# Optimization experiments

Hardware: AMD Instinct MI355X
Metric: run time of the kernel (lower is better)

## Reference

```python
"""One inference step of a 2-layer interleaved hybrid decoder: layer 0 = gated multi-scale retention (RetNet), layer 1 = gated Mamba-2 SSD mixer. Each layer: x + Mixer(RMSNorm(x)); final RMSNorm. Same weights serve a prompt group and a sample group.

Inputs:
  x_prompt   (BATCH, SEQ, D_MODEL)         positions 0..SEQ-1, fresh sequences (zero initial state)
  x_sample   (DEC_BATCH, DEC_SEQ, D_MODEL)  positions PAST_LEN..PAST_LEN+DEC_SEQ-1
  state_ret  (N_RET_LAYERS, DEC_BATCH, RET_HEADS, RET_DK, RET_DV)   retention recurrent state
  state_ssm  (N_SSM_LAYERS, DEC_BATCH, SSM_HEADS, SSM_DSTATE, SSM_HEADDIM)  SSD state (N x P per head)
  state_conv (N_SSM_LAYERS, DEC_BATCH, SSM_CONV-1, SSM_CONVDIM)  last (width-1) pre-conv x/B/C rows
  followed by the weights.
Output tuple (y_prompt, y_sample, ret_prompt, ret_sample, ssm_prompt, ssm_sample, conv_prompt, conv_sample):
  y_prompt    (BATCH, SEQ, D_MODEL)
  y_sample    (DEC_BATCH, DEC_SEQ, D_MODEL)
  ret_prompt  (N_RET_LAYERS, BATCH, RET_HEADS, RET_DK, RET_DV)
  ret_sample  (N_RET_LAYERS, DEC_BATCH, RET_HEADS, RET_DK, RET_DV)
  ssm_prompt  (N_SSM_LAYERS, BATCH, SSM_HEADS, SSM_DSTATE, SSM_HEADDIM)
  ssm_sample  (N_SSM_LAYERS, DEC_BATCH, SSM_HEADS, SSM_DSTATE, SSM_HEADDIM)
  conv_prompt (N_SSM_LAYERS, BATCH, SSM_CONV-1, SSM_CONVDIM)
  conv_sample (N_SSM_LAYERS, DEC_BATCH, SSM_CONV-1, SSM_CONVDIM)
"""
import math
import jax, jax.numpy as jnp
from jax import lax

D_MODEL = 1024
BATCH = 8
SEQ = 2048
DEPTH = 2
DEC_BATCH = 128
DEC_SEQ = 8
PAST_LEN = 16384

N_MIXERS = 2
N_RET_LAYERS = (DEPTH + 1) // 2
N_SSM_LAYERS = DEPTH // 2
RET_HEADS = 4
RET_DK = D_MODEL // RET_HEADS
RET_DV = 2 * RET_DK
RET_VW = RET_HEADS * RET_DV
RET_IN = 2 * RET_HEADS * RET_DK + 2 * RET_VW
SSM_DINNER = 2 * D_MODEL
SSM_HEADDIM = 64
SSM_HEADS = SSM_DINNER // SSM_HEADDIM
SSM_GROUPS = 8
SSM_DSTATE = 128
SSM_CONV = 4
SSM_CONVDIM = SSM_DINNER + 2 * SSM_GROUPS * SSM_DSTATE
SSM_IN = 2 * SSM_DINNER + 2 * SSM_GROUPS * SSM_DSTATE + SSM_HEADS
CHUNK = 128
ROPE_BASE = 10000.0
EPS = 1e-6


def _rms(x, axis=-1):
    xf = x.astype(jnp.float32)
    return xf * lax.rsqrt(jnp.mean(xf * xf, axis=axis, keepdims=True) + EPS)


def rmsnorm(x, g):
    return (_rms(x) * g.astype(jnp.float32)).astype(x.dtype)


def rope(x, pos):
    half = x.shape[-1] // 2
    freqs = ROPE_BASE ** (-jnp.arange(half, dtype=jnp.float32) / half)
    ang = pos.astype(jnp.float32)[:, None] * freqs[None, :]
    cos = jnp.cos(ang)[None, :, None, :]
    sin = jnp.sin(ang)[None, :, None, :]
    xf = x.astype(jnp.float32)
    x1, x2 = xf[..., :half], xf[..., half:]
    return jnp.concatenate([x1 * cos - x2 * sin, x1 * sin + x2 * cos], axis=-1).astype(x.dtype)


def chunked_linear_recurrence(q, k, v, log_a, s0):
    """Exact chunkwise form of S_t = a_t S_{t-1} + k_t^T v_t, o_t = q_t S_t.
    q, k (B, L, H, dk); v (B, L, H, dv); log_a (B, L, H); s0 (B, H, dk, dv)."""
    b, L, h, dk = q.shape
    dv = v.shape[-1]
    c = CHUNK if L % CHUNK == 0 else L
    n = L // c

    def to_chunks(t):
        return jnp.moveaxis(t.astype(jnp.float32).reshape((b, n, c) + t.shape[2:]), 1, 0)

    qs, ks, vs, las = to_chunks(q), to_chunks(k), to_chunks(v), to_chunks(log_a)
    mask = jnp.tril(jnp.ones((c, c), dtype=bool))

    def step(s, inp):
        qc, kc, vc, lac = inp
        cum = jnp.cumsum(lac, axis=1)
        cum_t = jnp.moveaxis(cum, 1, 2)
        diff = cum_t[..., :, None] - cum_t[..., None, :]
        decay = jnp.exp(jnp.where(mask, diff, -jnp.inf))
        scores = jnp.einsum('bihd,bjhd->bhij', qc, kc) * decay
        intra = jnp.einsum('bhij,bjhe->bihe', scores, vc)
        cross = jnp.einsum('bihd,bhde->bihe', qc, s) * jnp.exp(cum)[..., None]
        tail = jnp.exp(cum[:, -1:, :] - cum)
        s_new = jnp.exp(cum[:, -1, :])[..., None, None] * s + jnp.einsum('bjhd,bjh,bjhe->bhde', kc, tail, vc)
        return s_new, intra + cross

    s_fin, out = lax.scan(step, s0.astype(jnp.float32), (qs, ks, vs, las))
    out = jnp.moveaxis(out, 0, 1).reshape(b, L, h, dv)
    return out.astype(v.dtype), s_fin.astype(s0.dtype)


def retention_layer(h, s0, pos, w_in, head_norm, w_out):
    b, L, _ = h.shape
    proj = h @ w_in
    qk = RET_HEADS * RET_DK
    q = proj[..., :qk].reshape(b, L, RET_HEADS, RET_DK)
    k = proj[..., qk:2 * qk].reshape(b, L, RET_HEADS, RET_DK)
    v = proj[..., 2 * qk:2 * qk + RET_VW].reshape(b, L, RET_HEADS, RET_DV)
    gate = proj[..., 2 * qk + RET_VW:]
    q = rope(q, pos)
    k = rope(k, pos) * (RET_DK ** -0.5)
    log_gamma = jnp.log(1.0 - 2.0 ** (-5.0 - jnp.arange(RET_HEADS, dtype=jnp.float32)))
    log_a = jnp.broadcast_to(log_gamma, (b, L, RET_HEADS))
    o, s_new = chunked_linear_recurrence(q, k, v, log_a, s0)
    o = (_rms(o).reshape(b, L, RET_VW) * head_norm.astype(jnp.float32)).astype(h.dtype)
    return (o * jax.nn.silu(gate)) @ w_out, s_new


def trunk(x, ret_states, ssm_states, conv_states, pos, ret_norm, ret_w_in, ret_head_norm, ret_w_out,
          ssm_norm, ssm_w_in, ssm_conv_w, ssm_conv_b, ssm_dt_bias, ssm_a_log, ssm_d, ssm_gate_norm,
          ssm_w_out, final_norm):
    h = x
    ret_new, ssm_new, conv_new = [], [], []
    for i in range(DEPTH):
        j = i // N_MIXERS
        if i % N_MIXERS == 0:
            out, s = retention_layer(rmsnorm(h, ret_norm[j]), ret_states[j], pos,
                                     ret_w_in[j], ret_head_norm[j], ret_w_out[j])
            ret_new.append(s)
        else:
            out, s, cv = ssd_layer_full(rmsnorm(h, ssm_norm[j]), ssm_states[j], conv_states[j],
                                        ssm_w_in[j], ssm_conv_w[j], ssm_conv_b[j], ssm_dt_bias[j],
                                        ssm_a_log[j], ssm_d[j], ssm_gate_norm[j], ssm_w_out[j])
            ssm_new.append(s)
            conv_new.append(cv)
        h = h + out
    return rmsnorm(h, final_norm), jnp.stack(ret_new), jnp.stack(ssm_new), jnp.stack(conv_new)


def ssd_layer_full(h, s0, conv0, w_in, conv_w, conv_b, dt_bias, a_log, d_skip, gate_norm, w_out):
    b, L, _ = h.shape
    proj = h @ w_in
    z = proj[..., :SSM_DINNER]
    xbc = proj[..., SSM_DINNER:SSM_DINNER + SSM_CONVDIM]
    dt_raw = proj[..., SSM_DINNER + SSM_CONVDIM:]
    xpad = jnp.concatenate([conv0.astype(xbc.dtype), xbc], axis=1)
    conv = conv_b
    for w in range(SSM_CONV):
        conv = conv + xpad[:, w:w + L] * conv_w[w]
    xbc_c = jax.nn.silu(conv)
    new_conv = xpad[:, L:]
    gn = SSM_GROUPS * SSM_DSTATE
    rep = SSM_HEADS // SSM_GROUPS
    xs = xbc_c[..., :SSM_DINNER].reshape(b, L, SSM_HEADS, SSM_HEADDIM)
    bm = jnp.repeat(xbc_c[..., SSM_DINNER:SSM_DINNER + gn].reshape(b, L, SSM_GROUPS, SSM_DSTATE), rep, axis=2)
    cm = jnp.repeat(xbc_c[..., SSM_DINNER + gn:].reshape(b, L, SSM_GROUPS, SSM_DSTATE), rep, axis=2)
    dt = jax.nn.softplus(dt_raw.astype(jnp.float32) + dt_bias.astype(jnp.float32))
    log_a = dt * (-jnp.exp(a_log.astype(jnp.float32)))
    v = xs * dt[..., None].astype(xs.dtype)
    y, s_new = chunked_linear_recurrence(cm, bm, v, log_a, s0)
    y = (y + xs * d_skip[:, None]).reshape(b, L, SSM_DINNER)
    g = y * jax.nn.silu(z)
    g = _rms(g.reshape(b, L, SSM_GROUPS, SSM_DINNER // SSM_GROUPS)).reshape(b, L, SSM_DINNER)
    g = (g * gate_norm.astype(jnp.float32)).astype(h.dtype)
    return g @ w_out, s_new, new_conv


def setup_inputs(seed: int = 0) -> dict:
    key = jax.random.key(seed)
    ks = jax.random.split(key, 24)
    nr, ns = N_RET_LAYERS, N_SSM_LAYERS
    f32 = jnp.float32
    dt0 = jnp.exp(jax.random.uniform(ks[17], (ns, SSM_HEADS), f32) * (math.log(0.1) - math.log(0.001)) + math.log(0.001))
    return {
        "x_prompt": jax.random.normal(ks[0], (BATCH, SEQ, D_MODEL), f32),
        "x_sample": jax.random.normal(ks[1], (DEC_BATCH, DEC_SEQ, D_MODEL), f32),
        "state_ret": 0.1 * jax.random.normal(ks[2], (nr, DEC_BATCH, RET_HEADS, RET_DK, RET_DV), f32),
        "state_ssm": 0.1 * jax.random.normal(ks[3], (ns, DEC_BATCH, SSM_HEADS, SSM_DSTATE, SSM_HEADDIM), f32),
        "state_conv": jax.random.normal(ks[4], (ns, DEC_BATCH, SSM_CONV - 1, SSM_CONVDIM), f32),
        "ret_norm": 1.0 + 0.02 * jax.random.normal(ks[5], (nr, D_MODEL), f32),
        "ret_w_in": jax.random.normal(ks[6], (nr, D_MODEL, RET_IN), f32) * D_MODEL ** -0.5,
        "ret_head_norm": 1.0 + 0.02 * jax.random.normal(ks[7], (nr, RET_VW), f32),
        "ret_w_out": jax.random.normal(ks[8], (nr, RET_VW, D_MODEL), f32) * RET_VW ** -0.5,
        "ssm_norm": 1.0 + 0.02 * jax.random.normal(ks[9], (ns, D_MODEL), f32),
        "ssm_w_in": jax.random.normal(ks[10], (ns, D_MODEL, SSM_IN), f32) * D_MODEL ** -0.5,
        "ssm_conv_w": jax.random.normal(ks[11], (ns, SSM_CONV, SSM_CONVDIM), f32) * SSM_CONV ** -0.5,
        "ssm_conv_b": 0.01 * jax.random.normal(ks[12], (ns, SSM_CONVDIM), f32),
        "ssm_dt_bias": dt0 + jnp.log(-jnp.expm1(-dt0)),
        "ssm_a_log": jnp.log(jax.random.uniform(ks[13], (ns, SSM_HEADS), f32, 1.0, 16.0)),
        "ssm_d": 1.0 + 0.02 * jax.random.normal(ks[14], (ns, SSM_HEADS), f32),
        "ssm_gate_norm": 1.0 + 0.02 * jax.random.normal(ks[15], (ns, SSM_DINNER), f32),
        "ssm_w_out": jax.random.normal(ks[16], (ns, SSM_DINNER, D_MODEL), f32) * SSM_DINNER ** -0.5,
        "final_norm": 1.0 + 0.02 * jax.random.normal(ks[18], (D_MODEL,), f32),
    }


def reference(x_prompt, x_sample, state_ret, state_ssm, state_conv, ret_norm, ret_w_in, ret_head_norm,
              ret_w_out, ssm_norm, ssm_w_in, ssm_conv_w, ssm_conv_b, ssm_dt_bias, ssm_a_log, ssm_d,
              ssm_gate_norm, ssm_w_out, final_norm):
    weights = (ret_norm, ret_w_in, ret_head_norm, ret_w_out, ssm_norm, ssm_w_in, ssm_conv_w, ssm_conv_b,
               ssm_dt_bias, ssm_a_log, ssm_d, ssm_gate_norm, ssm_w_out, final_norm)
    bp = x_prompt.shape[0]
    dt = x_prompt.dtype
    ret0 = jnp.zeros((N_RET_LAYERS, bp, RET_HEADS, RET_DK, RET_DV), dt)
    ssm0 = jnp.zeros((N_SSM_LAYERS, bp, SSM_HEADS, SSM_DSTATE, SSM_HEADDIM), dt)
    conv0 = jnp.zeros((N_SSM_LAYERS, bp, SSM_CONV - 1, SSM_CONVDIM), dt)
    pos_p = jnp.arange(x_prompt.shape[1], dtype=jnp.int32)
    pos_s = PAST_LEN + jnp.arange(x_sample.shape[1], dtype=jnp.int32)
    y_prompt, ret_p, ssm_p, conv_p = trunk(x_prompt, ret0, ssm0, conv0, pos_p, *weights)
    y_sample, ret_s, ssm_s, conv_s = trunk(x_sample, state_ret, state_ssm, state_conv, pos_s, *weights)
    return (y_prompt, y_sample, ret_p, ret_s, ssm_p, ssm_s, conv_p, conv_s)
```

## Files before the change

### kernel.hip

```cpp
#include <hip/hip_runtime.h>
#include <hip/hip_cooperative_groups.h>
#include <stdint.h>
#include <stdio.h>
namespace cg = cooperative_groups;

typedef __attribute__((ext_vector_type(8))) short bf16x8;
typedef __attribute__((ext_vector_type(4))) short s16x4;
typedef __attribute__((ext_vector_type(4))) float f32x4;
typedef unsigned short u16;
typedef __attribute__((ext_vector_type(4))) unsigned int u32x4;
typedef __attribute__((ext_vector_type(2))) unsigned int u32x2;

#define NTHR 512
#define T_TOK 17408
#define NPROMPT 16384
#define LDS_BYTES 143360
#define PROJ_LD 6208

constexpr size_t OFF_WT0 = 0;
constexpr size_t OFF_WT1 = OFF_WT0 + (size_t)6144 * 1024 * 2;
constexpr size_t OFF_WT2 = OFF_WT1 + (size_t)1024 * 2048 * 2;
constexpr size_t OFF_WT3 = OFF_WT2 + (size_t)6272 * 1024 * 2;
constexpr size_t OFF_ROPE = OFF_WT3 + (size_t)1024 * 2048 * 2;
constexpr size_t OFF_H = OFF_ROPE + (size_t)2056 * 128 * 8;
// ... 59 lines not shown
__device__ __forceinline__ bf16x8 cat8(s16x4 a, s16x4 b) {
  bf16x8 r;
  r[0] = a[0]; r[1] = a[1]; r[2] = a[2]; r[3] = a[3];
  r[4] = b[0]; r[5] = b[1]; r[6] = b[2]; r[7] = b[3];
  return r;
}
__device__ __forceinline__ bf16x8 trfrag(const unsigned char* img, int rs, int kbase, int nbase, int lane) {
  const int g = lane >> 4, q = (lane & 15) >> 2, pp = lane & 3;
  const unsigned char* a = img + (kbase + 8 * g + q) * rs + (nbase + 4 * pp) * 2;
  s16x4 t0 = trread(a);
  s16x4 t1 = trread(a + 4 * rs);
  return cat8(t0, t1);
}

__device__ __forceinline__ int colmap_retin(int p) {
  if (p < 2048) {
    int hb = p & ~255, pp = p & 255;
    int gi = pp >> 5, half = (pp >> 4) & 1, c = pp & 15;
    return hb + half * 128 + gi * 16 + c;
  }
  return p;
}

__device__ void transpose_tile(const float* __restrict__ W, u16* __restrict__ Wt, int K, int N, int mode, int nt, int kt,
                               unsigned char* smem, const int tid) {
  float* tile = (float*)smem;
#pragma unroll
  for (int i = 0; i < 8; ++i) {
    int idx = tid + NTHR * i;
    int kk = idx >> 6, nn = idx & 63;
    int n = nt * 64 + nn;
    int src = (mode == 1) ? colmap_retin(n) : n;
    float v = 0.f;
    if (src < N) v = W[(size_t)(kt * 64 + kk) * N + src];
    tile[kk * 65 + nn] = v;
  }
  __syncthreads();
  {
    int n = tid >> 3, kc = tid & 7;
    float v[8];
#pragma unroll
    for (int j = 0; j < 8; ++j) v[j] = tile[(kc * 8 + j) * 65 + n];
    u32x4 o;
    o.x = pack2(v[0], v[1]); o.y = pack2(v[2], v[3]); o.z = pack2(v[4], v[5]); o.w = pack2(v[6], v[7]);
    *(u32x4*)(Wt + (size_t)(nt * 64 + n) * K + kt * 64 + kc * 8) = o;
  }
  __syncthreads();
}

__device__ void phase_prep(const Params& p, unsigned char* smem, const int rep) {
  const int tid = (int)p.tidx;
  for (int rr = 0; rr < rep; ++rr) {
  u16* Wt0 = (u16*)(p.ws + OFF_WT0);
  u16* Wt1 = (u16*)(p.ws + OFF_WT1);
  u16* Wt2 = (u16*)(p.ws + OFF_WT2);
  u16* Wt3 = (u16*)(p.ws + OFF_WT3);
  const int n0 = 1536, n1 = 512, n2 = 1568, n3 = 512;
  for (int t = blockIdx.x; t < n0 + n1 + n2 + n3; t += gridDim.x) {
    if (t < n0) {
      transpose_tile(p.ret_w_in, Wt0, 1024, 6144, 1, t >> 4, t & 15, smem, tid);
    } else if (t < n0 + n1) {
      int u = t - n0;
      transpose_tile(p.ret_w_out, Wt1, 2048, 1024, 0, u >> 5, u & 31, smem, tid);
    } else if (t < n0 + n1 + n2) {
      int u = t - n0 - n1;
      transpose_tile(p.ssm_w_in, Wt2, 1024, 6176, 0, u >> 4, u & 15, smem, tid);
    } else {
      int u = t - n0 - n1 - n2;
      transpose_tile(p.ssm_w_out, Wt3, 2048, 1024, 0, u >> 5, u & 31, smem, tid);
    }
  }
  float2* rope = (float2*)(p.ws + OFF_ROPE);
  const int gtid = blockIdx.x * NTHR + tid, gn = gridDim.x * NTHR;
  for (int idx = gtid; idx < 2056 * 128; idx += gn) {
    int pi = idx >> 7, i = idx & 127;
    int pos = pi < 2048 ? pi : 16384 + (pi - 2048);
    float freq = (float)exp2(-(double)i * (13.287712379549449 / 128.0));
    float ang = (float)pos * freq;
    float sn, cs;
    sincosf(ang, &sn, &cs);
    rope[idx] = make_float2(cs, sn);
  }
  u16* H = (u16*)(p.ws + OFF_H);
  const int lane = tid & 63, w = (int)p.wv;
  for (int row = blockIdx.x * 8 + w; row < T_TOK; row += gridDim.x * 8) {
    const float* xr = xrow(p, row);
    float4 v[4];
    float ss = 0.f;
#pragma unroll
    for (int i = 0; i < 4; ++i) {
      v[i] = *(const float4*)(xr + i * 256 + lane * 4);
      ss += v[i].x * v[i].x + v[i].y * v[i].y + v[i].z * v[i].z + v[i].w * v[i].w;
    }
    ss = wave_sum(ss);
    float rstd = rsqrtf(ss * (1.0f / 1024.0f) + 1e-6f);
#pragma unroll
    for (int i = 0; i < 4; ++i) {
      float4 gg = *(const float4*)(p.ret_norm + i * 256 + lane * 4);
      u32x2 o;
      o.x = pack2(v[i].x * rstd * gg.x, v[i].y * rstd * gg.y);
      o.y = pack2(v[i].z * rstd * gg.z, v[i].w * rstd * gg.w);
      *(u32x2*)(H + (size_t)row * 1024 + i * 256 + lane * 4) = o;
    }
  }
  }
}

template <int MODE>
__device__ void phase_norm(const Params& p, const float* __restrict__ X, const float* __restrict__ gain, const int rep) {
  const int tid = (int)p.tidx, lane = tid & 63, w = (int)p.wv;
  u16* H = (u16*)(p.ws + OFF_H);
  for (int row0 = blockIdx.x * 8 + w; row0 < T_TOK * rep; row0 += gridDim.x * 8) {
    const int row = row0 % T_TOK;
    const float* xr = X + (size_t)row * 1024;
    float4 v[4];
    float ss = 0.f;
#pragma unroll
    for (int i = 0; i < 4; ++i) {
      v[i] = *(const float4*)(xr + i * 256 + lane * 4);
      ss += v[i].x * v[i].x + v[i].y * v[i].y + v[i].z * v[i].z + v[i].w * v[i].w;
    }
    ss = wave_sum(ss);
    float rstd = rsqrtf(ss * (1.0f / 1024.0f) + 1e-6f);
#pragma unroll
    for (int i = 0; i < 4; ++i) {
      float4 gg = *(const float4*)(gain + i * 256 + lane * 4);
      if (MODE == 0) {
        u32x2 o;
        o.x = pack2(v[i].x * rstd * gg.x, v[i].y * rstd * gg.y);
        o.y = pack2(v[i].z * rstd * gg.z, v[i].w * rstd * gg.w);
        *(u32x2*)(H + (size_t)row * 1024 + i * 256 + lane * 4) = o;
      } else {
        float4 o = make_float4(v[i].x * rstd * gg.x, v[i].y * rstd * gg.y, v[i].z * rstd * gg.z, v[i].w * rstd * gg.w);
        *(float4*)(p.out + OUT_Y + (size_t)row * 1024 + i * 256 + lane * 4) = o;
      }
    }
  }
}

template <int EPI, int NH>
__device__ void gemm_phase(const Params& p, const u16* __restrict__ A, const u16* __restrict__ Bt, const int K, const int NT,
                           const float* __restrict__ resid, float* __restrict__ outf, unsigned char* smem, const int rep,
                           const int mtiles, const int nt0 = 0, const bool rev = false) {
  constexpr int BM = 256, BN = 128, BK = 64, LR = 144;
  constexpr int BUFB = (BM + BN) * LR;
  float* rstdS = (float*)(smem + 2 * BUFB);
  const int tid = (int)p.tidx, lane = tid & 63, w = (int)p.wv;
  const int wm = w >> 1, wn = w & 1, l15 = lane & 15, g = lane >> 4;
  const int KT = K / BK;
  const int ntiles = mtiles * NT;
  const float* parts = (const float*)(p.ws + OFF_PARTS);
  const int srow = tid >> 3, skc = tid & 7;

  for (int tile0 = rev ? (int)(gridDim.x - 1 - blockIdx.x) : (int)blockIdx.x; tile0 < ntiles * rep; tile0 += gridDim.x) {
    const int tile = tile0 % ntiles;
    const int mt = tile / NT, nt = tile - mt * NT + nt0;
    const int m0 = mt * BM, n0 = nt * BN;
// ... 758 lines not shown
#pragma unroll
        for (int r = 0; r < 4; ++r) {
          const int i = 16 * fi + 4 * g + r;
          float o = in[x][r] + cr[x][r] * __expf(ci[r]);
          const float gv = bf2f(gzc[x][r]);
          float val;
          if (MODE == 0) {
            ss[r] += o * o;
            val = o * gn * silu(gv);
          } else {
            const float xs = bf2f(*(const u16*)(Vs + i * VS + e * 2));
            const float y = o + xs * dsk;
            const float gg = y * silu(gv);
            ss[r] += gg * gg;
            val = gg * gn;
          }
          aout[(size_t)(r0 + i) * 2048 + ocol] = f2bf(val);
        }
      }
#pragma unroll
      for (int r = 0; r < 4; ++r) {
        const float v = row16_sum(ss[r]);
        if (l15 == 0) {
          const int i = 16 * fi + 4 * g + r;
          const int slot = (MODE == 0) ? (h * 16 + s * 2 + (w & 1)) : ((h >> 2) * 8 + (h & 3) * 2 + (w & 1));
          parts[(size_t)(r0 + i) * 64 + slot] = v;
        }
      }
    }
    __syncthreads();
   }
  }
#undef PF_ISSUE
  {
    float* so;
    int pitch;
    if (MODE == 0) { so = p.out + OUT_RETP + ((size_t)(b * 4 + h) * 256) * 512 + s * 64; pitch = 512; }
    else { so = p.out + OUT_SSMP + ((size_t)(b * 32 + h) * 128) * 64; pitch = 64; }
#pragma unroll
    for (int mf = 0; mf < MF; ++mf)
#pragma unroll
      for (int nf = 0; nf < 4; ++nf)
#pragma unroll
        for (int r = 0; r < 4; ++r)
          so[(size_t)(dw + 16 * mf + 4 * g + r) * pitch + 16 * nf + l15] = S[mf][nf][r];
  }
}

#define SAMPLE_DECODE(ITEM, B_, H_, S_)                              \
  const int B_ = (ITEM) >> 5;                                        \
  const int H_ = (MODE == 0) ? (((ITEM) >> 3) & 3) : ((ITEM) & 31);  \
  const int S_ = (MODE == 0) ? ((ITEM) & 7) : 0;

#define SAMPLE_ISSUE(SET, ITEM)                                                                                       \
  {                                                                                                                \
    SAMPLE_DECODE(ITEM, b_, h_, s_)                                                                                \
    const int row0_ = NPROMPT + b_ * 8;                                                                            \
    int qcol_, kcol_, vcol_;                                                                                       \
    if (MODE == 0) { qcol_ = h_ * 256; kcol_ = 1024 + h_ * 256; vcol_ = 2048 + h_ * 512 + s_ * 64; }               \
    else { qcol_ = 3072 + (h_ >> 2) * 128; kcol_ = 2048 + (h_ >> 2) * 128; vcol_ = h_ * 64; }                      \
    const float* s0_ = (MODE == 0) ? p.state_ret + ((size_t)(b_ * 4 + h_) * 256) * 512 + s_ * 64                   \
                                   : p.state_ssm + ((size_t)(b_ * 32 + h_) * 128) * 64;                            \
    _Pragma("unroll") for (int x = 0; x < RPT; ++x)                                                                \
        sv[SET][x] = *(const float4*)(s0_ + (size_t)(dg * RPT + x) * pitch + eq * 4);                                 \
    if (tid < 2 * DK) {                                                                                            \
      const int which_ = tid / DK, c_ = tid % DK;                                                                  \
      rqk[SET] = *(const u32x4*)(src + (size_t)(row0_ + c_ / CPR) * sstride + (which_ ? kcol_ : qcol_) + (c_ % CPR) * 8); \
    }                                                                                                              \
    if (tid < 64) rv[SET] = *(const u32x4*)(src + (size_t)(row0_ + (tid >> 3)) * sstride + vcol_ + (tid & 7) * 8);      \
    gzs[SET] = gsrc[(size_t)(row0_ + w) * PROJ_LD + ((MODE == 0) ? (4096 + h_ * 512 + s_ * 64) : (h_ * 64)) + lane];      \
    if (MODE == 1 && tid < 16)                                                                                     \
      pcu[SET] = (tid < 8) ? cumv[(size_t)(row0_ + tid) * 32 + h_] : dtv[(size_t)(row0_ + tid - 8) * 32 + h_];          \
  }

template <int DK, int MODE>
__device__ void rec_sample_loop(const Params& p, unsigned char* smem, const int rep) {
  float* qS = (float*)smem;
  float* kS = qS + 8 * DK;
  float* vS = kS + 8 * DK;
  float* scS = vS + 512;
  float* redS = scS + 64;
  float* cuS = redS + 16384;
  float* qT = cuS + 64;
  float* kT = qT + 8 * DK;
  const int tid = (int)p.tidx, lane = tid & 63, w = tid >> 6;
  constexpr int CPR = DK / 8, RPT = DK / 32;
  const int dg = tid >> 4, eq = tid & 15;
  const int pitch = (MODE == 0) ? 512 : 64;
  const u16* src = (MODE == 0) ? (const u16*)(p.ws + OFF_PROJ) : (const u16*)(p.ws + OFF_XBCC);
  const int sstride = (MODE == 0) ? PROJ_LD : 4096;
  const u16* gsrc = (const u16*)(p.ws + OFF_PROJ);
  const float* dtv = (const float*)(p.ws + OFF_DT);
  const float* cumv = (const float*)(p.ws + OFF_CUM);
  u16* aout = (u16*)(p.ws + OFF_A2);
  float* parts = (float*)(p.ws + OFF_PARTS);

  u32x4 rqk[2] = {(u32x4){0u, 0u, 0u, 0u}, (u32x4){0u, 0u, 0u, 0u}}, rv[2] = {(u32x4){0u, 0u, 0u, 0u}, (u32x4){0u, 0u, 0u, 0u}};
  float4 sv[2][RPT];
  u16 gzs[2] = {0, 0};
  float pcu[2] = {0.f, 0.f};
  const int nitems = 4096 * rep;
  const int G = (int)gridDim.x;
  int vz;
  asm volatile("v_mov_b32 %0, 0" : "=v"(vz));
  if ((int)blockIdx.x < nitems) SAMPLE_ISSUE(0, ((int)blockIdx.x & 4095) + vz)
  for (int itb = blockIdx.x; itb < nitems; itb += 2 * G) {
#pragma unroll
   for (int par = 0; par < 2; ++par) {
    const int item0 = itb + par * G;
    if (item0 < nitems) {
    if (item0 + G < nitems) SAMPLE_ISSUE(par ^ 1, ((item0 + G) & 4095) + vz)
    __builtin_amdgcn_sched_barrier(0);
    const int item = (item0 & 4095) + vz;
    SAMPLE_DECODE(item, b, h, s)
    const int row0 = NPROMPT + b * 8;
    const u16 gzv = gzs[par];
    const u32x4 rqkc = rqk[par], rvc = rv[par];
    if (tid < 2 * DK) {
      const int which = tid / DK, c = tid % DK;
      float* dst = (which ? kS : qS) + (c / CPR) * DK + (c % CPR) * 8;
      dst[0] = bf2f((u16)(rqkc.x & 0xffff)); dst[1] = bf2f((u16)(rqkc.x >> 16));
      dst[2] = bf2f((u16)(rqkc.y & 0xffff)); dst[3] = bf2f((u16)(rqkc.y >> 16));
      dst[4] = bf2f((u16)(rqkc.z & 0xffff)); dst[5] = bf2f((u16)(rqkc.z >> 16));
      dst[6] = bf2f((u16)(rqkc.w & 0xffff)); dst[7] = bf2f((u16)(rqkc.w >> 16));
      float* dT = (which ? kT : qT) + ((c % CPR) * 8) * 8 + (c / CPR);
#pragma unroll
      for (int x = 0; x < 8; ++x) dT[x * 8] = dst[x];
    }
    if (tid < 64) {
      float* dst = vS + (tid >> 3) * 64 + (tid & 7) * 8;
      dst[0] = bf2f((u16)(rvc.x & 0xffff)); dst[1] = bf2f((u16)(rvc.x >> 16));
      dst[2] = bf2f((u16)(rvc.y & 0xffff)); dst[3] = bf2f((u16)(rvc.y >> 16));
      dst[4] = bf2f((u16)(rvc.z & 0xffff)); dst[5] = bf2f((u16)(rvc.z >> 16));
      dst[6] = bf2f((u16)(rvc.w & 0xffff)); dst[7] = bf2f((u16)(rvc.w >> 16));
    }
    if (MODE == 1 && tid < 16) cuS[tid] = pcu[par];
    __syncthreads();
    float cum[8], u[8];
    if (MODE == 0) {
      const float lg = logf(1.0f - exp2f(-5.0f - (float)h));
#pragma unroll
      for (int t = 0; t < 8; ++t) { cum[t] = (float)(t + 1) * lg; u[t] = 1.f; }
    } else {
#pragma unroll
      for (int t = 0; t < 8; ++t) { cum[t] = cuS[t]; u[t] = cuS[8 + t]; }
    }
    {
      const int pair = tid >> 3, part = tid & 7;
      const int i = pair >> 3, jj = pair & 7;
      float d = 0.f;
      const float* qp = qS + i * DK + part * (DK / 8);
      const float* kp = kS + jj * DK + part * (DK / 8);
#pragma unroll 8
      for (int x = 0; x < DK / 8; ++x) d += qp[x] * kp[x];
      d += __shfl_xor(d, 1); d += __shfl_xor(d, 2); d += __shfl_xor(d, 4);
      if (part == 0) {
        float ci = 0.f, cj = 0.f, uj = 0.f;
#pragma unroll
        for (int t = 0; t < 8; ++t) { if (t == i) ci = cum[t]; if (t == jj) { cj = cum[t]; uj = u[t]; } }
        scS[pair] = (jj <= i) ? d * __expf(ci - cj) * uj : 0.f;
      }
    }
    float* s1 = (MODE == 0) ? p.out + OUT_RETS + ((size_t)(b * 4 + h) * 256) * 512 + s * 64
                            : p.out + OUT_SSMS + ((size_t)(b * 32 + h) * 128) * 64;
    {
      float4 cx[4];
      {
        float4 vw[8];
#pragma unroll
        for (int jj = 0; jj < 8; ++jj) {
          float4 v = *(const float4*)(vS + jj * 64 + eq * 4);
          const float wj = u[jj] * __expf(cum[7] - cum[jj]);
          vw[jj] = make_float4(v.x * wj, v.y * wj, v.z * wj, v.w * wj);
        }
        const float atot = __expf(cum[7]);
#pragma unroll
        for (int i = 0; i < 4; ++i) cx[i] = make_float4(0.f, 0.f, 0.f, 0.f);
#pragma unroll
        for (int x = 0; x < RPT; ++x) {
          __builtin_amdgcn_sched_barrier(0);
          const int d = dg * RPT + x;
          const float4 so = sv[par][x];
          float4 sn = make_float4(so.x * atot, so.y * atot, so.z * atot, so.w * atot);
          const float4 k0 = *(const float4*)(kT + d * 8), k1 = *(const float4*)(kT + d * 8 + 4);
          const float kq[8] = {k0.x, k0.y, k0.z, k0.w, k1.x, k1.y, k1.z, k1.w};
#pragma unroll
          for (int jj = 0; jj < 8; ++jj) {
            const float kk = kq[jj];
            sn.x += kk * vw[jj].x; sn.y += kk * vw[jj].y; sn.z += kk * vw[jj].z; sn.w += kk * vw[jj].w;
          }
          *(float4*)(s1 + (size_t)d * pitch + eq * 4) = sn;
          const float4 q0 = *(const float4*)(qT + d * 8);
          const float qv[4] = {q0.x, q0.y, q0.z, q0.w};
#pragma unroll
          for (int i = 0; i < 4; ++i) {
            const float qq = qv[i];
            cx[i].x += qq * so.x; cx[i].y += qq * so.y; cx[i].z += qq * so.z; cx[i].w += qq * so.w;
          }
        }
      }
      __builtin_amdgcn_sched_barrier(0);
#pragma unroll
      for (int i = 0; i < 4; ++i) {
        *(float4*)(redS + (dg * 8 + i) * 64 + eq * 4) = cx[i];
        cx[i] = make_float4(0.f, 0.f, 0.f, 0.f);
      }
#pragma unroll
      for (int x = 0; x < RPT; ++x) {
        __builtin_amdgcn_sched_barrier(0);
        const int d = dg * RPT + x;
        const float4 so = sv[par][x];
        const float4 q1 = *(const float4*)(qT + d * 8 + 4);
        const float qv[4] = {q1.x, q1.y, q1.z, q1.w};
#pragma unroll
        for (int i = 0; i < 4; ++i) {
          const float qq = qv[i];
          cx[i].x += qq * so.x; cx[i].y += qq * so.y; cx[i].z += qq * so.z; cx[i].w += qq * so.w;
        }
      }
      __builtin_amdgcn_sched_barrier(0);
#pragma unroll
      for (int i = 0; i < 4; ++i) {
        *(float4*)(redS + (dg * 8 + 4 + i) * 64 + eq * 4) = cx[i];
      }
    }
    __syncthreads();
    {
      const int i = w, e = lane;
      float o = 0.f;
#pragma unroll
      for (int ww = 0; ww < 32; ++ww) o += redS[(ww * 8 + i) * 64 + e];
      float ci = 0.f;
#pragma unroll
      for (int t = 0; t < 8; ++t) if (t == i) ci = cum[t];
      o *= __expf(ci);
#pragma unroll
      for (int jj = 0; jj < 8; ++jj) if (jj <= i) o += scS[i * 8 + jj] * vS[jj * 64 + e];
      const int row = row0 + i;
      const float gv = bf2f(gzv);
      if (MODE == 0) {
        const float ssq = wave_sum(o * o);
        const float val = o * p.ret_head_norm[h * 512 + s * 64 + e] * silu(gv);
        aout[(size_t)row * 2048 + h * 512 + s * 64 + e] = f2bf(val);
        if (lane < 2) parts[(size_t)row * 64 + h * 16 + s * 2 + lane] = lane == 0 ? ssq : 0.f;
      } else {
        const float y = o + vS[i * 64 + e] * p.ssm_d[h];
        const float gg = y * silu(gv);
        const float ssq = wave_sum(gg * gg);
        aout[(size_t)row * 2048 + h * 64 + e] = f2bf(gg * p.ssm_gate_norm[h * 64 + e]);
        if (lane < 2) parts[(size_t)row * 64 + (h >> 2) * 8 + (h & 3) * 2 + lane] = lane == 0 ? ssq : 0.f;
      }
    }
    __syncthreads();
    }
   }
  }
}

template <int DK, int MODE>
__device__ void phase_rec(const Params& p, unsigned char* smem, const int rep_p, const int rep_s) {
  for (int item = blockIdx.x; item < 256 * rep_p; item += gridDim.x) rec_prompt_item<DK, MODE>(p, item & 255, smem);
  rec_sample_loop<DK, MODE>(p, smem, rep_s);
}

#ifndef PHASE_MASK
#define PHASE_MASK 0x3ff
#endif
#ifndef DUP_MASK
#define DUP_MASK 0x000
#endif
#define XB_TMO      128
#define XB_XCNT(j)  (256  + 64 * (j))
#define XB_XSUB(j)  (1280 + 64 * (j))
#define XB_XGEN(j)  (2304 + 64 * (j))
#define XB_TOP      3328
#define XB_TOPGEN   3392
#define XCD_BAR_WORDS 3456
#define XB_SPIN_CAP (1u << 20)
#define LAS __attribute__((address_space(3)))
__device__ __forceinline__ unsigned xb_ld(unsigned* p) { return __hip_atomic_load(p, __ATOMIC_RELAXED, __HIP_MEMORY_SCOPE_AGENT); }
__device__ __forceinline__ unsigned xb_add(unsigned* p, unsigned v) { return __hip_atomic_fetch_add(p, v, __ATOMIC_RELAXED, __HIP_MEMORY_SCOPE_AGENT); }
__device__ __forceinline__ unsigned xb_xcc_id() { return (unsigned)__builtin_amdgcn_s_getreg((3 << 11) | 20) & 0xFu; }
#define XB_SPIN(cond, bar) do { unsigned _sp = 0; while (cond) { __builtin_amdgcn_s_sleep(1); \
    if ((++_sp & 255u) == 0u) { if (xb_ld(&(bar)[XB_TMO])) break; if (_sp > XB_SPIN_CAP) { atomicAdd(&(bar)[XB_TMO], 1u); break; } } } } while (0)
struct XcdBarrier {
  unsigned* bar; unsigned x;
  volatile LAS unsigned* st;
};
__device__ __forceinline__ XcdBarrier xcd_barrier_post(unsigned* bar, volatile LAS unsigned* st, const int tid) {
  XcdBarrier b; b.bar = bar; b.x = xb_xcc_id(); b.st = st;
  if (tid == 0) (void)xb_add(&bar[XB_XCNT(b.x)], 1u);
  return b;
}
__device__ __forceinline__ void xcd_barrier_complete(unsigned* bar, unsigned x, unsigned& nloc, unsigned& nx) {
  const unsigned G = gridDim.x * gridDim.y * gridDim.z;
  unsigned sum, cnt, mine, sp = 0u;
  for (;;) {
    sum = 0u; cnt = 0u; mine = 0u;
#pragma unroll
    for (unsigned j = 0; j < 16; ++j) { const unsigned c = xb_ld(&bar[XB_XCNT(j)]); sum += c; cnt += (c > 0u) ? 1u : 0u; mine = (j == x) ? c : mine; }
    if (sum == G) break;
    __builtin_amdgcn_s_sleep(1);
    if ((++sp & 255u) == 0u) { if (xb_ld(&bar[XB_TMO])) break; if (sp > XB_SPIN_CAP) { atomicAdd(&bar[XB_TMO], 1u); break; } }
  }
  nloc = mine > 0u ? mine : 1u; nx = cnt > 0u ? cnt : 1u;
}
__device__ __forceinline__ void xcd_barrier(const XcdBarrier& b, const int wvs) {
  int wvl_ = wvs;
  asm volatile("" : "+s"(wvl_));
  const int tid = wvl_ * 64 + (int)__builtin_amdgcn_mbcnt_hi(~0u, __builtin_amdgcn_mbcnt_lo(~0u, 0u));
  asm volatile("s_waitcnt vmcnt(0)" ::: "memory");
  __syncthreads();
  if (tid == 0) {
    unsigned* bar = b.bar;
    __builtin_amdgcn_s_waitcnt(0);
    unsigned nloc = b.st[0], nx = b.st[1];
    if (nloc == 0u) { xcd_barrier_complete(bar, b.x, nloc, nx); b.st[0] = nloc; b.st[1] = nx; }
    const unsigned old = xb_add(&bar[XB_XSUB(b.x)], 1u);
    const unsigned gen = old / nloc;
    if (old + 1u == (gen + 1u) * nloc) {
      __builtin_amdgcn_fence(__ATOMIC_RELEASE, "agent");
      asm volatile("s_waitcnt vmcnt(0)" ::: "memory");
      const unsigned og = xb_add(&bar[XB_TOP], 1u);
      const unsigned tg = og / nx;
      if (og + 1u == (tg + 1u) * nx) xb_add(&bar[XB_TOPGEN], 1u);
      else XB_SPIN(xb_ld(&bar[XB_TOPGEN]) == tg, bar);
      __builtin_amdgcn_fence(__ATOMIC_ACQUIRE, "agent");
      xb_add(&bar[XB_XGEN(b.x)], 1u);
      asm volatile("s_waitcnt vmcnt(0)" ::: "memory");
    } else {
      XB_SPIN(xb_ld(&bar[XB_XGEN(b.x)]) == gen, bar);
      __builtin_amdgcn_fence(__ATOMIC_ACQUIRE, "agent");
      asm volatile("s_waitcnt vmcnt(0)" ::: "memory");
    }
  }
  __syncthreads();
}

template <typename T>
__device__ __forceinline__ T* as_global(T* q) {
  return (T*)(__attribute__((address_space(1))) T*)q;
}

template <int PH>
__device__ __forceinline__ void run_phase(Params p, unsigned char* smem, const int wvs) {
  {
    long long z_ = 0;
    asm volatile("" : "+s"(z_));
    p.ws += z_; p.out += z_;
  }
  {
    int wvl_ = wvs;
    asm volatile("" : "+s"(wvl_));
    p.tidx = wvl_ * 64 + (int)__builtin_amdgcn_mbcnt_hi(~0u, __builtin_amdgcn_mbcnt_lo(~0u, 0u));
    p.wv = wvl_;
  }
  const int rep = 1 + (int)((p.dup >> PH) & 1);
  if (PH == 0) phase_prep(p, smem, rep);
  if (PH == 1) gemm8_phase<0>(p, (const u16*)(p.ws + OFF_H), (const u16*)(p.ws + OFF_WT0), 1024, 24, smem, rep);
  if (PH == 2) phase_rec<256, 0>(p, smem, rep, 1 + (int)((p.dup >> (PH + 16)) & 1));
  if (PH == 3)
  {
    gemm_phase<1, 4>(p, (const u16*)(p.ws + OFF_A2), (const u16*)(p.ws + OFF_WT1), 2048, 8, nullptr,
                     (float*)(p.ws + OFF_X1), smem, rep, 64);
    __syncthreads();
    gemm_sample_rows<4>(p, (const u16*)(p.ws + OFF_A2), (const u16*)(p.ws + OFF_WT1), nullptr, (float*)(p.ws + OFF_X1), smem, rep);
  }
  if (PH == 4) phase_norm<0>(p, (const float*)(p.ws + OFF_X1), p.ssm_norm, rep);
  if (PH == 5) {
    gemm8_phase<2>(p, (const u16*)(p.ws + OFF_H), (const u16*)(p.ws + OFF_WT2), 1024, 24, smem, rep);
    __syncthreads();
    gemm_phase<2, 0>(p, (const u16*)(p.ws + OFF_H), (const u16*)(p.ws + OFF_WT2), 1024, 1, nullptr, nullptr, smem, 1, 68, 48, true);
  }
  if (PH == 6) phase_conv(p, smem, rep);
  if (PH == 7) phase_rec<128, 1>(p, smem, rep, 1 + (int)((p.dup >> (PH + 16)) & 1));
  if (PH == 8)
  {
    gemm_phase<1, 8>(p, (const u16*)(p.ws + OFF_A2), (const u16*)(p.ws + OFF_WT3), 2048, 8,
                     (const float*)(p.ws + OFF_X1), (float*)(p.ws + OFF_X2), smem, rep, 64);
    __syncthreads();
    gemm_sample_rows<8>(p, (const u16*)(p.ws + OFF_A2), (const u16*)(p.ws + OFF_WT3), (const float*)(p.ws + OFF_X1),
                        (float*)(p.ws + OFF_X2), smem, rep);
  }
  if (PH == 9) phase_norm<1>(p, (const float*)(p.ws + OFF_X2), p.final_norm, rep);
}

#define RUN_PHASE(k)                                   \
  if ((PHASE_MASK >> k) & 1) {                         \
    if (lo <= k && k <= hi) {                          \
      run_phase<k>(p, smem, wvs);                      \
      if (k < hi) { xcd_barrier(xb, wvs); if ((p.dup >> 30) & 1) { xcd_barrier(xb, wvs); xcd_barrier(xb, wvs); } } \
    }                                                  \
  }

__global__ void __launch_bounds__(NTHR) fwd_megakernel(Params p) {
  __shared__ __attribute__((aligned(16))) unsigned char smem[LDS_BYTES];
  cg::grid_group grid = cg::this_grid();
  const int lo = (int)p.phase_lo, hi = (int)p.phase_hi;
  if (lo > 1000) grid.sync();
  volatile LAS unsigned* xst = (volatile LAS unsigned*)(smem + LDS_BYTES - 16);
  const int wvs = __builtin_amdgcn_readfirstlane((int)(threadIdx.x >> 6));
  if (threadIdx.x == 0) { xst[0] = 0u; xst[1] = 0u; }
  __syncthreads();
  const XcdBarrier xb = xcd_barrier_post((unsigned*)(p.ws + OFF_BAR), xst, (int)threadIdx.x);
  RUN_PHASE(0)
  RUN_PHASE(1)
  RUN_PHASE(2)
  RUN_PHASE(3)
  RUN_PHASE(4)
  RUN_PHASE(5)
  RUN_PHASE(6)
  RUN_PHASE(7)
// ... 40 lines not shown
```

Before: 1.439 ms.

## Use MFMA for sample-recurrence state update and defer later weight transposes

The decode-sample recurrence loop now computes the q·k scores, the q·S readout and the k^T(v·w) state update with bf16 16x16x32 MFMA instructions. Each wave owns a slice of state rows, so the cross-wave reduction shrinks from 32 to 8 partials. LDS is double-buffered per parity, which removes the per-item trailing barrier. Separately, transposes of the later-layer weights move from the prep phase into the tail of the first GEMM phase, run on blocks that would otherwise idle. The trade-off is bf16 rounding of the state and k/v in the update, where the old code did this arithmetic in fp32, plus a more complex phase schedule.

```diff
diff --git a/kernel.hip b/kernel.hip
--- a/kernel.hip
+++ b/kernel.hip
@@ -135,24 +135,8 @@
   const int tid = (int)p.tidx;
   for (int rr = 0; rr < rep; ++rr) {
   u16* Wt0 = (u16*)(p.ws + OFF_WT0);
-  u16* Wt1 = (u16*)(p.ws + OFF_WT1);
-  u16* Wt2 = (u16*)(p.ws + OFF_WT2);
-  u16* Wt3 = (u16*)(p.ws + OFF_WT3);
-  const int n0 = 1536, n1 = 512, n2 = 1568, n3 = 512;
-  for (int t = blockIdx.x; t < n0 + n1 + n2 + n3; t += gridDim.x) {
-    if (t < n0) {
-      transpose_tile(p.ret_w_in, Wt0, 1024, 6144, 1, t >> 4, t & 15, smem, tid);
-    } else if (t < n0 + n1) {
-      int u = t - n0;
-      transpose_tile(p.ret_w_out, Wt1, 2048, 1024, 0, u >> 5, u & 31, smem, tid);
-    } else if (t < n0 + n1 + n2) {
-      int u = t - n0 - n1;
-      transpose_tile(p.ssm_w_in, Wt2, 1024, 6176, 0, u >> 4, u & 15, smem, tid);
-    } else {
-      int u = t - n0 - n1 - n2;
-      transpose_tile(p.ssm_w_out, Wt3, 2048, 1024, 0, u >> 5, u & 31, smem, tid);
-    }
-  }
+  for (int t = blockIdx.x; t < 1536; t += gridDim.x)
+    transpose_tile(p.ret_w_in, Wt0, 1024, 6144, 1, t >> 4, t & 15, smem, tid);
   float2* rope = (float2*)(p.ws + OFF_ROPE);
   const int gtid = blockIdx.x * NTHR + tid, gn = gridDim.x * NTHR;
   for (int idx = gtid; idx < 2056 * 128; idx += gn) {
@@ -186,6 +170,27 @@
       *(u32x2*)(H + (size_t)row * 1024 + i * 256 + lane * 4) = o;
     }
   }
+  }
+}
+
+__device__ void transpose_later_weights(const Params& p, unsigned char* smem, const int first_blk) {
+  const int tid = (int)p.tidx;
+  u16* Wt1 = (u16*)(p.ws + OFF_WT1);
+  u16* Wt2 = (u16*)(p.ws + OFF_WT2);
+  u16* Wt3 = (u16*)(p.ws + OFF_WT3);
+  const int n1 = 512, n2 = 1568, n3 = 512;
+  if ((int)blockIdx.x < first_blk) return;
+  const int nb = (int)gridDim.x - first_blk;
+  for (int t = (int)blockIdx.x - first_blk; t < n1 + n2 + n3; t += nb) {
+    if (t < n1) {
+      transpose_tile(p.ret_w_out, Wt1, 2048, 1024, 0, t >> 5, t & 31, smem, tid);
+    } else if (t < n1 + n2) {
+      int u = t - n1;
+      transpose_tile(p.ssm_w_in, Wt2, 1024, 6176, 0, u >> 4, u & 15, smem, tid);
+    } else {
+      int u = t - n1 - n2;
+      transpose_tile(p.ssm_w_out, Wt3, 2048, 1024, 0, u >> 5, u & 31, smem, tid);
+    }
   }
 }
 
@@ -1050,7 +1055,7 @@
   const int H_ = (MODE == 0) ? (((ITEM) >> 3) & 3) : ((ITEM) & 31);  \
   const int S_ = (MODE == 0) ? ((ITEM) & 7) : 0;
 
-#define SAMPLE_ISSUE(SET, ITEM)                                                                                       \
+#define SAMPLE_ISSUE(SET, ITEM)                                                                                     \
   {                                                                                                                \
     SAMPLE_DECODE(ITEM, b_, h_, s_)                                                                                \
     const int row0_ = NPROMPT + b_ * 8;                                                                            \
@@ -1059,48 +1064,53 @@
     else { qcol_ = 3072 + (h_ >> 2) * 128; kcol_ = 2048 + (h_ >> 2) * 128; vcol_ = h_ * 64; }                      \
     const float* s0_ = (MODE == 0) ? p.state_ret + ((size_t)(b_ * 4 + h_) * 256) * 512 + s_ * 64                   \
                                    : p.state_ssm + ((size_t)(b_ * 32 + h_) * 128) * 64;                            \
-    _Pragma("unroll") for (int x = 0; x < RPT; ++x)                                                                \
-        sv[SET][x] = *(const float4*)(s0_ + (size_t)(dg * RPT + x) * pitch + eq * 4);                                 \
+    _Pragma("unroll") for (int db = 0; db < NB; ++db)                                                              \
+      _Pragma("unroll") for (int eb = 0; eb < 4; ++eb)                                                             \
+        _Pragma("unroll") for (int r = 0; r < 4; ++r)                                                              \
+          sv[SET][db][eb][r] = s0_[(size_t)(dbase + 16 * db + 4 * g + r) * pitch + 16 * eb + l15];                \
     if (tid < 2 * DK) {                                                                                            \
       const int which_ = tid / DK, c_ = tid % DK;                                                                  \
       rqk[SET] = *(const u32x4*)(src + (size_t)(row0_ + c_ / CPR) * sstride + (which_ ? kcol_ : qcol_) + (c_ % CPR) * 8); \
     }                                                                                                              \
-    if (tid < 64) rv[SET] = *(const u32x4*)(src + (size_t)(row0_ + (tid >> 3)) * sstride + vcol_ + (tid & 7) * 8);      \
-    gzs[SET] = gsrc[(size_t)(row0_ + w) * PROJ_LD + ((MODE == 0) ? (4096 + h_ * 512 + s_ * 64) : (h_ * 64)) + lane];      \
+    if (tid < 64) {                                                                                                \
+      rv[SET] = *(const u32x4*)(src + (size_t)(row0_ + (tid >> 3)) * sstride + vcol_ + (tid & 7) * 8);             \
+      if (MODE == 1) {                                                                                             \
+        pvc[SET] = cumv[(size_t)(row0_ + (tid >> 3)) * 32 + h_];                                                   \
+        pvu[SET] = dtv[(size_t)(row0_ + (tid >> 3)) * 32 + h_];                                                    \
+        pvl[SET] = cumv[(size_t)(row0_ + 7) * 32 + h_];                                                            \
+      }                                                                                                            \
+    }                                                                                                              \
+    gzs[SET] = gsrc[(size_t)(row0_ + w) * PROJ_LD + ((MODE == 0) ? (4096 + h_ * 512 + s_ * 64) : (h_ * 64)) + lane]; \
     if (MODE == 1 && tid < 16)                                                                                     \
-      pcu[SET] = (tid < 8) ? cumv[(size_t)(row0_ + tid) * 32 + h_] : dtv[(size_t)(row0_ + tid - 8) * 32 + h_];          \
+      pcu[SET] = (tid < 8) ? cumv[(size_t)(row0_ + tid) * 32 + h_] : dtv[(size_t)(row0_ + tid - 8) * 32 + h_];     \
   }
 
 template <int DK, int MODE>
 __device__ void rec_sample_loop(const Params& p, unsigned char* smem, const int rep) {
-  float* qS = (float*)smem;
-  float* kS = qS + 8 * DK;
-  float* vS = kS + 8 * DK;
-  float* scS = vS + 512;
-  float* redS = scS + 64;
-  float* cuS = redS + 16384;
-  float* qT = cuS + 64;
-  float* kT = qT + 8 * DK;
+  constexpr int SET_FLOATS = 8 * DK + 8 * DK + 512 + 64 + 4096 + 64 + (DK * 8 + 64 * 8) / 2;
   const int tid = (int)p.tidx, lane = tid & 63, w = tid >> 6;
-  constexpr int CPR = DK / 8, RPT = DK / 32;
-  const int dg = tid >> 4, eq = tid & 15;
+  const int l15 = lane & 15, g = lane >> 4;
+  constexpr int CPR = DK / 8;
+  constexpr int DPW = DK / 8;
+  constexpr int NB = DPW / 16;
+  const int dbase = w * DPW;
   const int pitch = (MODE == 0) ? 512 : 64;
-  const u16* src = (MODE == 0) ? (const u16*)(p.ws + OFF_PROJ) : (const u16*)(p.ws + OFF_XBCC);
+  int vz;
+  asm volatile("v_mov_b32 %0, 0" : "=v"(vz));
+  const u16* src = ((MODE == 0) ? (const u16*)(p.ws + OFF_PROJ) : (const u16*)(p.ws + OFF_XBCC)) + vz;
   const int sstride = (MODE == 0) ? PROJ_LD : 4096;
-  const u16* gsrc = (const u16*)(p.ws + OFF_PROJ);
-  const float* dtv = (const float*)(p.ws + OFF_DT);
-  const float* cumv = (const float*)(p.ws + OFF_CUM);
+  const u16* gsrc = (const u16*)(p.ws + OFF_PROJ) + vz;
+  const float* dtv = (const float*)(p.ws + OFF_DT) + vz;
+  const float* cumv = (const float*)(p.ws + OFF_CUM) + vz;
   u16* aout = (u16*)(p.ws + OFF_A2);
   float* parts = (float*)(p.ws + OFF_PARTS);
 
   u32x4 rqk[2] = {(u32x4){0u, 0u, 0u, 0u}, (u32x4){0u, 0u, 0u, 0u}}, rv[2] = {(u32x4){0u, 0u, 0u, 0u}, (u32x4){0u, 0u, 0u, 0u}};
-  float4 sv[2][RPT];
+  f32x4 sv[2][NB][4];
   u16 gzs[2] = {0, 0};
-  float pcu[2] = {0.f, 0.f};
+  float pcu[2] = {0.f, 0.f}, pvc[2] = {0.f, 0.f}, pvu[2] = {1.f, 1.f}, pvl[2] = {0.f, 0.f};
   const int nitems = 4096 * rep;
   const int G = (int)gridDim.x;
-  int vz;
-  asm volatile("v_mov_b32 %0, 0" : "=v"(vz));
   if ((int)blockIdx.x < nitems) SAMPLE_ISSUE(0, ((int)blockIdx.x & 4095) + vz)
   for (int itb = blockIdx.x; itb < nitems; itb += 2 * G) {
 #pragma unroll
@@ -1114,6 +1124,15 @@
     const int row0 = NPROMPT + b * 8;
     const u16 gzv = gzs[par];
     const u32x4 rqkc = rqk[par], rvc = rv[par];
+    float* qS = (float*)smem + par * SET_FLOATS;
+    float* kS = qS + 8 * DK;
+    float* vS = kS + 8 * DK;
+    float* scS = vS + 512;
+    float* redS = scS + 64;
+    float* cuS = redS + 4096;
+    u16* kTb = (u16*)(cuS + 64);
+    u16* vwTb = kTb + DK * 8;
+    const float lgh = (MODE == 0) ? logf(1.0f - exp2f(-5.0f - (float)h)) : 0.f;
     if (tid < 2 * DK) {
       const int which = tid / DK, c = tid % DK;
       float* dst = (which ? kS : qS) + (c / CPR) * DK + (c % CPR) * 8;
@@ -1121,105 +1140,113 @@
       dst[2] = bf2f((u16)(rqkc.y & 0xffff)); dst[3] = bf2f((u16)(rqkc.y >> 16));
       dst[4] = bf2f((u16)(rqkc.z & 0xffff)); dst[5] = bf2f((u16)(rqkc.z >> 16));
       dst[6] = bf2f((u16)(rqkc.w & 0xffff)); dst[7] = bf2f((u16)(rqkc.w >> 16));
-      float* dT = (which ? kT : qT) + ((c % CPR) * 8) * 8 + (c / CPR);
-#pragma unroll
-      for (int x = 0; x < 8; ++x) dT[x * 8] = dst[x];
+      if (which) {
+        u16* dT = kTb + ((c % CPR) * 8) * 8 + (c / CPR);
+        dT[0 * 8] = (u16)(rqkc.x & 0xffff); dT[1 * 8] = (u16)(rqkc.x >> 16);
+        dT[2 * 8] = (u16)(rqkc.y & 0xffff); dT[3 * 8] = (u16)(rqkc.y >> 16);
+        dT[4 * 8] = (u16)(rqkc.z & 0xffff); dT[5 * 8] = (u16)(rqkc.z >> 16);
+        dT[6 * 8] = (u16)(rqkc.w & 0xffff); dT[7 * 8] = (u16)(rqkc.w >> 16);
+      }
     }
     if (tid < 64) {
-      float* dst = vS + (tid >> 3) * 64 + (tid & 7) * 8;
-      dst[0] = bf2f((u16)(rvc.x & 0xffff)); dst[1] = bf2f((u16)(rvc.x >> 16));
-      dst[2] = bf2f((u16)(rvc.y & 0xffff)); dst[3] = bf2f((u16)(rvc.y >> 16));
-      dst[4] = bf2f((u16)(rvc.z & 0xffff)); dst[5] = bf2f((u16)(rvc.z >> 16));
-      dst[6] = bf2f((u16)(rvc.w & 0xffff)); dst[7] = bf2f((u16)(rvc.w >> 16));
+      const int t = tid >> 3, kc = tid & 7;
+      float vv[8];
+      vv[0] = bf2f((u16)(rvc.x & 0xffff)); vv[1] = bf2f((u16)(rvc.x >> 16));
+      vv[2] = bf2f((u16)(rvc.y & 0xffff)); vv[3] = bf2f((u16)(rvc.y >> 16));
+      vv[4] = bf2f((u16)(rvc.z & 0xffff)); vv[5] = bf2f((u16)(rvc.z >> 16));
+      vv[6] = bf2f((u16)(rvc.w & 0xffff)); vv[7] = bf2f((u16)(rvc.w >> 16));
+      float* dst = vS + t * 64 + kc * 8;
+      const float wt = (MODE == 0) ? __expf((float)(7 - t) * lgh) : pvu[par] * __expf(pvl[par] - pvc[par]);
+      u16* dT = vwTb + (kc * 8) * 8 + t;
+#pragma unroll
+      for (int x = 0; x < 8; ++x) { dst[x] = vv[x]; dT[x * 8] = f2bf(vv[x] * wt); }
     }
     if (MODE == 1 && tid < 16) cuS[tid] = pcu[par];
     __syncthreads();
     float cum[8], u[8];
     if (MODE == 0) {
-      const float lg = logf(1.0f - exp2f(-5.0f - (float)h));
-#pragma unroll
-      for (int t = 0; t < 8; ++t) { cum[t] = (float)(t + 1) * lg; u[t] = 1.f; }
+#pragma unroll
+      for (int t = 0; t < 8; ++t) { cum[t] = (float)(t + 1) * lgh; u[t] = 1.f; }
     } else {
 #pragma unroll
       for (int t = 0; t < 8; ++t) { cum[t] = cuS[t]; u[t] = cuS[8 + t]; }
     }
+    if (w == 0) {
+      f32x4 sacc = (f32x4){0.f, 0.f, 0.f, 0.f};
+#pragma unroll
+      for (int ks = 0; ks < DK / 32; ++ks) {
+        const float* qp = qS + (l15 & 7) * DK + ks * 32 + 8 * g;
+        const float* kp = kS + (l15 & 7) * DK + ks * 32 + 8 * g;
+        const float4 a0 = *(const float4*)qp, a1 = *(const float4*)(qp + 4);
+        const float4 b0 = *(const float4*)kp, b1 = *(const float4*)(kp + 4);
+        u32x4 qa_, kb_;
+        qa_.x = pack2(a0.x, a0.y); qa_.y = pack2(a0.z, a0.w); qa_.z = pack2(a1.x, a1.y); qa_.w = pack2(a1.z, a1.w);
+        kb_.x = pack2(b0.x, b0.y); kb_.y = pack2(b0.z, b0.w); kb_.z = pack2(b1.x, b1.y); kb_.w = pack2(b1.z, b1.w);
+        sacc = __builtin_amdgcn_mfma_f32_16x16x32_bf16(__builtin_bit_cast(bf16x8, qa_), __builtin_bit_cast(bf16x8, kb_), sacc, 0, 0, 0);
+      }
+      if (g < 2 && l15 < 8) {
+        float cj = 0.f, uj = 0.f;
+#pragma unroll
+        for (int t = 0; t < 8; ++t) if (t == l15) { cj = cum[t]; uj = u[t]; }
+#pragma unroll
+        for (int r = 0; r < 4; ++r) {
+          const int i = 4 * g + r;
+          float ci = 0.f;
+#pragma unroll
+          for (int t = 0; t < 8; ++t) if (t == i) ci = cum[t];
+          scS[i * 8 + l15] = (l15 <= i) ? sacc[r] * __expf(ci - cj) * uj : 0.f;
+        }
+      }
+    }
     {
-      const int pair = tid >> 3, part = tid & 7;
-      const int i = pair >> 3, jj = pair & 7;
-      float d = 0.f;
-      const float* qp = qS + i * DK + part * (DK / 8);
-      const float* kp = kS + jj * DK + part * (DK / 8);
-#pragma unroll 8
-      for (int x = 0; x < DK / 8; ++x) d += qp[x] * kp[x];
-      d += __shfl_xor(d, 1); d += __shfl_xor(d, 2); d += __shfl_xor(d, 4);
-      if (part == 0) {
-        float ci = 0.f, cj = 0.f, uj = 0.f;
-#pragma unroll
-        for (int t = 0; t < 8; ++t) { if (t == i) ci = cum[t]; if (t == jj) { cj = cum[t]; uj = u[t]; } }
-        scS[pair] = (jj <= i) ? d * __expf(ci - cj) * uj : 0.f;
-      }
-    }
-    float* s1 = (MODE == 0) ? p.out + OUT_RETS + ((size_t)(b * 4 + h) * 256) * 512 + s * 64
-                            : p.out + OUT_SSMS + ((size_t)(b * 32 + h) * 128) * 64;
-    {
-      float4 cx[4];
+      float* s1 = (MODE == 0) ? p.out + OUT_RETS + ((size_t)(b * 4 + h) * 256) * 512 + s * 64
+                              : p.out + OUT_SSMS + ((size_t)(b * 32 + h) * 128) * 64;
+      const float atot = __expf(cum[7]);
+      const bf16x8 zero8 = (bf16x8){0, 0, 0, 0, 0, 0, 0, 0};
+      bf16x8 kA[NB], vB[4], qa;
+#pragma unroll
+      for (int db = 0; db < NB; ++db) {
+        const bf16x8 t8 = *(const bf16x8*)(kTb + (dbase + 16 * db + l15) * 8);
+        kA[db] = (g == 0) ? t8 : zero8;
+      }
+#pragma unroll
+      for (int eb = 0; eb < 4; ++eb) {
+        const bf16x8 t8 = *(const bf16x8*)(vwTb + (16 * eb + l15) * 8);
+        vB[eb] = (g == 0) ? t8 : zero8;
+      }
       {
-        float4 vw[8];
-#pragma unroll
-        for (int jj = 0; jj < 8; ++jj) {
-          float4 v = *(const float4*)(vS + jj * 64 + eq * 4);
-          const float wj = u[jj] * __expf(cum[7] - cum[jj]);
-          vw[jj] = make_float4(v.x * wj, v.y * wj, v.z * wj, v.w * wj);
+        const float* qrow = qS + (l15 & 7) * DK + dbase + 4 * g;
+        const float4 q0 = *(const float4*)qrow;
+        float4 q1 = make_float4(0.f, 0.f, 0.f, 0.f);
+        if (NB == 2) q1 = *(const float4*)(qrow + 16);
+        u32x4 qq;
+        qq.x = pack2(q0.x, q0.y); qq.y = pack2(q0.z, q0.w); qq.z = pack2(q1.x, q1.y); qq.w = pack2(q1.z, q1.w);
+        if (l15 >= 8) qq = (u32x4){0u, 0u, 0u, 0u};
+        qa = __builtin_bit_cast(bf16x8, qq);
+      }
+#pragma unroll
+      for (int eb = 0; eb < 4; ++eb) {
+        u32x4 sb;
+        sb.x = pack2(sv[par][0][eb][0], sv[par][0][eb][1]);
+        sb.y = pack2(sv[par][0][eb][2], sv[par][0][eb][3]);
+        if (NB == 2) {
+          sb.z = pack2(sv[par][NB - 1][eb][0], sv[par][NB - 1][eb][1]);
+          sb.w = pack2(sv[par][NB - 1][eb][2], sv[par][NB - 1][eb][3]);
+        } else { sb.z = 0u; sb.w = 0u; }
+        const f32x4 o3 = __builtin_amdgcn_mfma_f32_16x16x32_bf16(qa, __builtin_bit_cast(bf16x8, sb),
+                                                                 (f32x4){0.f, 0.f, 0.f, 0.f}, 0, 0, 0);
+        if (g < 2) {
+#pragma unroll
+          for (int r = 0; r < 4; ++r) redS[(w * 8 + 4 * g + r) * 64 + 16 * eb + l15] = o3[r];
         }
-        const float atot = __expf(cum[7]);
-#pragma unroll
-        for (int i = 0; i < 4; ++i) cx[i] = make_float4(0.f, 0.f, 0.f, 0.f);
-#pragma unroll
-        for (int x = 0; x < RPT; ++x) {
-          __builtin_amdgcn_sched_barrier(0);
-          const int d = dg * RPT + x;
-          const float4 so = sv[par][x];
-          float4 sn = make_float4(so.x * atot, so.y * atot, so.z * atot, so.w * atot);
-          const float4 k0 = *(const float4*)(kT + d * 8), k1 = *(const float4*)(kT + d * 8 + 4);
-          const float kq[8] = {k0.x, k0.y, k0.z, k0.w, k1.x, k1.y, k1.z, k1.w};
-#pragma unroll
-          for (int jj = 0; jj < 8; ++jj) {
-            const float kk = kq[jj];
-            sn.x += kk * vw[jj].x; sn.y += kk * vw[jj].y; sn.z += kk * vw[jj].z; sn.w += kk * vw[jj].w;
-          }
-          *(float4*)(s1 + (size_t)d * pitch + eq * 4) = sn;
-          const float4 q0 = *(const float4*)(qT + d * 8);
-          const float qv[4] = {q0.x, q0.y, q0.z, q0.w};
-#pragma unroll
-          for (int i = 0; i < 4; ++i) {
-            const float qq = qv[i];
-            cx[i].x += qq * so.x; cx[i].y += qq * so.y; cx[i].z += qq * so.z; cx[i].w += qq * so.w;
-          }
+#pragma unroll
+        for (int db = 0; db < NB; ++db) {
+          f32x4 c = sv[par][db][eb];
+          c[0] *= atot; c[1] *= atot; c[2] *= atot; c[3] *= atot;
+          const f32x4 dn = __builtin_amdgcn_mfma_f32_16x16x32_bf16(kA[db], vB[eb], c, 0, 0, 0);
+#pragma unroll
+          for (int r = 0; r < 4; ++r) s1[(size_t)(dbase + 16 * db + 4 * g + r) * pitch + 16 * eb + l15] = dn[r];
         }
-      }
-      __builtin_amdgcn_sched_barrier(0);
-#pragma unroll
-      for (int i = 0; i < 4; ++i) {
-        *(float4*)(redS + (dg * 8 + i) * 64 + eq * 4) = cx[i];
-        cx[i] = make_float4(0.f, 0.f, 0.f, 0.f);
-      }
-#pragma unroll
-      for (int x = 0; x < RPT; ++x) {
-        __builtin_amdgcn_sched_barrier(0);
-        const int d = dg * RPT + x;
-        const float4 so = sv[par][x];
-        const float4 q1 = *(const float4*)(qT + d * 8 + 4);
-        const float qv[4] = {q1.x, q1.y, q1.z, q1.w};
-#pragma unroll
-        for (int i = 0; i < 4; ++i) {
-          const float qq = qv[i];
-          cx[i].x += qq * so.x; cx[i].y += qq * so.y; cx[i].z += qq * so.z; cx[i].w += qq * so.w;
-        }
-      }
-      __builtin_amdgcn_sched_barrier(0);
-#pragma unroll
-      for (int i = 0; i < 4; ++i) {
-        *(float4*)(redS + (dg * 8 + 4 + i) * 64 + eq * 4) = cx[i];
       }
     }
     __syncthreads();
@@ -1227,7 +1254,7 @@
       const int i = w, e = lane;
       float o = 0.f;
 #pragma unroll
-      for (int ww = 0; ww < 32; ++ww) o += redS[(ww * 8 + i) * 64 + e];
+      for (int ww = 0; ww < 8; ++ww) o += redS[(ww * 8 + i) * 64 + e];
       float ci = 0.f;
 #pragma unroll
       for (int t = 0; t < 8; ++t) if (t == i) ci = cum[t];
@@ -1249,10 +1276,10 @@
         if (lane < 2) parts[(size_t)row * 64 + (h >> 2) * 8 + (h & 3) * 2 + lane] = lane == 0 ? ssq : 0.f;
       }
     }
-    __syncthreads();
     }
    }
   }
+  __syncthreads();
 }
 
 template <int DK, int MODE>
@@ -1355,7 +1382,11 @@
   }
   const int rep = 1 + (int)((p.dup >> PH) & 1);
   if (PH == 0) phase_prep(p, smem, rep);
-  if (PH == 1) gemm8_phase<0>(p, (const u16*)(p.ws + OFF_H), (const u16*)(p.ws + OFF_WT0), 1024, 24, smem, rep);
+  if (PH == 1) {
+    gemm8_phase<0>(p, (const u16*)(p.ws + OFF_H), (const u16*)(p.ws + OFF_WT0), 1024, 24, smem, rep);
+    __syncthreads();
+    transpose_later_weights(p, smem, (68 * 24) % (int)gridDim.x);
+  }
   if (PH == 2) phase_rec<256, 0>(p, smem, rep, 1 + (int)((p.dup >> (PH + 16)) & 1));
   if (PH == 3)
   {
```

Result: faster. 1.393 ms (-3.1%).
